# Optimization experiments

Measured on AMD Instinct MI355X. Metric: run time of the kernel, lower is better.

The kernel has to match this reference:

```python
import math
import jax, jax.numpy as jnp
from jax import lax

D_MODEL = 1024
BATCH = 4
SEQ = 8192
DEPTH = 4

GRID_W = 64
CTX_LEN = 256
HEAD_DIM = 64
MIX_WIDTH = D_MODEL
N_GROUPS = 4
GROUP_WIDTH = MIX_WIDTH // N_GROUPS
DIFF_HEADS = GROUP_WIDTH // HEAD_DIM
DIFF_QK_DIM = HEAD_DIM // 2
SWA_HEADS = GROUP_WIDTH // HEAD_DIM
SWA_KV_HEADS = 2
SWA_GROUP = SWA_HEADS // SWA_KV_HEADS
SWA_WINDOW = 128
SWA_BLOCK = 128
NA_HEADS = GROUP_WIDTH // HEAD_DIM
NA_ROWS_MAX = 8
NA_COLS = 16
SCONV_CH = GROUP_WIDTH
SCONV_WIDTH = 3
D_FF = 2816
FFN_CONV_WIDTH = 3
Q_BLOCK = 128
ROPE_THETA = 10000.0
EPS = 1e-6
NEG_INF = -1e30

A_Q = DIFF_HEADS * 2 * DIFF_QK_DIM
A_K = A_Q
A_V = DIFF_HEADS * HEAD_DIM
A_COLS = A_Q + A_K + A_V
B_Q = SWA_HEADS * HEAD_DIM
B_KV = SWA_KV_HEADS * HEAD_DIM
B_COLS = B_Q + 2 * B_KV
C_W = NA_HEADS * HEAD_DIM
C_COLS = 3 * C_W
D_COLS = 3 * SCONV_CH
IN_COLS = A_COLS + B_COLS + C_COLS + D_COLS


def rmsnorm(x, w):
    xf = x.astype(jnp.float32)
    y = xf * lax.rsqrt(jnp.mean(xf * xf, axis=-1, keepdims=True) + EPS)
    return (y * w.astype(jnp.float32)).astype(x.dtype)


def modulate(x, shift, scale):
    return x * (1.0 + scale) + shift


def dwconv3(x, w):
    xp = jnp.pad(x, ((0, 0), (1, 1), (0, 0)))
    return xp[:, :-2] * w[0] + xp[:, 1:-1] * w[1] + xp[:, 2:] * w[2]


def axial_rope_angles(n_tokens, dim):
    t = jnp.arange(n_tokens)
    rows = (t // GRID_W).astype(jnp.float32)
    cols = (t % GRID_W).astype(jnp.float32)
    quarter = dim // 4
    freqs = ROPE_THETA ** (-(jnp.arange(quarter, dtype=jnp.float32) / quarter))
    return rows[:, None] * freqs[None], cols[:, None] * freqs[None]


def _rot_half(x, ang):
    cos = jnp.cos(ang).astype(x.dtype)
    sin = jnp.sin(ang).astype(x.dtype)
    x1, x2 = jnp.split(x, 2, axis=-1)
    return jnp.concatenate([x1 * cos - x2 * sin, x2 * cos + x1 * sin], axis=-1)


def apply_axial_rope(x, ang_row, ang_col):
    half = x.shape[-1] // 2
    return jnp.concatenate([_rot_half(x[..., :half], ang_row), _rot_half(x[..., half:], ang_col)], axis=-1)


def merge_heads(o):
    b, h, s, d = o.shape
    return o.transpose(0, 2, 1, 3).reshape(b, s, h * d)


def diff_attention(h_l, h_c, lam_q1, lam_k1, lam_q2, lam_k2, subln_w, layer_idx, ang_row, ang_col, need_ctx):
    f32 = jnp.float32
    lambda_init = 0.8 - 0.6 * math.exp(-0.3 * layer_idx)
    lam = (jnp.exp(jnp.sum(lam_q1.astype(f32) * lam_k1.astype(f32)))
           - jnp.exp(jnp.sum(lam_q2.astype(f32) * lam_k2.astype(f32))) + lambda_init)
    scale = DIFF_QK_DIM ** -0.5

    def qkv(h):
        b, s, _ = h.shape
        q = h[..., :A_Q].reshape(b, s, DIFF_HEADS, 2, DIFF_QK_DIM).transpose(0, 2, 3, 1, 4)
        k = h[..., A_Q:A_Q + A_K].reshape(b, s, DIFF_HEADS, 2, DIFF_QK_DIM).transpose(0, 2, 3, 1, 4)
        v = h[..., A_Q + A_K:].reshape(b, s, DIFF_HEADS, HEAD_DIM).transpose(0, 2, 1, 3)
        return q, k, v

    def attend(q, k, v):
        s = jnp.einsum('bhiqd,bhikd->bhiqk', q, k).astype(f32) * scale
        p = jax.nn.softmax(s, axis=-1)
        w = (p[:, :, 0] - lam * p[:, :, 1]).astype(v.dtype)
        o = jnp.einsum('bhqk,bhkd->bhqd', w, v)
        return rmsnorm(o, subln_w) * (1.0 - lambda_init)

    ql, kl, vl = qkv(h_l)
    qc, kc, vc = qkv(h_c)
    ql = apply_axial_rope(ql, ang_row, ang_col)
    kl = apply_axial_rope(kl, ang_row, ang_col)
    k_all = jnp.concatenate([kl, kc], axis=3)
    v_all = jnp.concatenate([vl, vc], axis=2)
    b, h, _, s, d = ql.shape
    nb = s // Q_BLOCK
    qb = ql.reshape(b, h, 2, nb, Q_BLOCK, d).transpose(3, 0, 1, 2, 4, 5)
    ob = lax.map(lambda q: attend(q, k_all, v_all), qb)
    o_l = merge_heads(ob.transpose(1, 2, 0, 3, 4).reshape(b, h, s, HEAD_DIM))
    o_c = merge_heads(attend(qc, kc, vc)) if need_ctx else None
    return o_l, o_c


def window_gqa(h_l, h_c, sink, ang_row, ang_col, need_ctx):
    f32 = jnp.float32
    scale = HEAD_DIM ** -0.5
    sink_f = sink.astype(f32).reshape(SWA_KV_HEADS, SWA_GROUP)

    def qkv(h):
        b, s, _ = h.shape
        q = h[..., :B_Q].reshape(b, s, SWA_KV_HEADS, SWA_GROUP, HEAD_DIM).transpose(0, 2, 3, 1, 4)
        k = h[..., B_Q:B_Q + B_KV].reshape(b, s, SWA_KV_HEADS, HEAD_DIM).transpose(0, 2, 1, 3)
        v = h[..., B_Q + B_KV:].reshape(b, s, SWA_KV_HEADS, HEAD_DIM).transpose(0, 2, 1, 3)
        return q, k, v

    ql, kl, vl = qkv(h_l)
    qc, kc, vc = qkv(h_c)
    ql = apply_axial_rope(ql, ang_row, ang_col)
    kl = apply_axial_rope(kl, ang_row, ang_col)
    b, _, _, s, d = ql.shape
    n_ctx = kc.shape[2]
    nb = s // SWA_BLOCK
    pad = ((0, 0), (0, 0), (SWA_BLOCK, SWA_BLOCK), (0, 0))
    kp = jnp.pad(kl, pad).reshape(b, SWA_KV_HEADS, nb + 2, SWA_BLOCK, d)
    vp = jnp.pad(vl, pad).reshape(b, SWA_KV_HEADS, nb + 2, SWA_BLOCK, d)
    kband = jnp.concatenate([kp[:, :, 0:nb], kp[:, :, 1:nb + 1], kp[:, :, 2:nb + 2]], axis=3)
    vband = jnp.concatenate([vp[:, :, 0:nb], vp[:, :, 1:nb + 1], vp[:, :, 2:nb + 2]], axis=3)
    qb = ql.reshape(b, SWA_KV_HEADS, SWA_GROUP, nb, SWA_BLOCK, d)
    s_loc = jnp.einsum('bkgnqd,bknjd->bkgnqj', qb, kband).astype(f32) * scale
    blk = jnp.arange(nb)[:, None, None]
    qpos = blk * SWA_BLOCK + jnp.arange(SWA_BLOCK)[None, :, None]
    kpos = blk * SWA_BLOCK - SWA_BLOCK + jnp.arange(3 * SWA_BLOCK)[None, None, :]
    band = (jnp.abs(kpos - qpos) <= SWA_WINDOW) & (kpos >= 0) & (kpos < s)
    s_loc = jnp.where(band, s_loc, NEG_INF)
    s_ctx = jnp.einsum('bkgnqd,bkld->bkgnql', qb, kc).astype(f32) * scale
    s_snk = jnp.broadcast_to(sink_f[None, :, :, None, None, None], s_loc.shape[:-1] + (1,))
    p = jax.nn.softmax(jnp.concatenate([s_loc, s_ctx, s_snk], axis=-1), axis=-1)
    nk = 3 * SWA_BLOCK
    o = (jnp.einsum('bkgnqj,bknjd->bkgnqd', p[..., :nk].astype(vl.dtype), vband)
         + jnp.einsum('bkgnql,bkld->bkgnqd', p[..., nk:nk + n_ctx].astype(vl.dtype), vc))
    o_l = merge_heads(o.reshape(b, SWA_HEADS, s, d))
    o_c = None
    if need_ctx:
        sc = jnp.einsum('bkgqd,bkld->bkgql', qc, kc).astype(f32) * scale
        sc_snk = jnp.broadcast_to(sink_f[None, :, :, None, None], sc.shape[:-1] + (1,))
        pc = jax.nn.softmax(jnp.concatenate([sc, sc_snk], axis=-1), axis=-1)
        oc = jnp.einsum('bkgql,bkld->bkgqd', pc[..., :n_ctx].astype(vc.dtype), vc)
        o_c = merge_heads(oc.reshape(b, SWA_HEADS, n_ctx, d))
    return o_l, o_c


def neighborhood_attention(h_l, h_c, rpb, need_ctx):
    f32 = jnp.float32
    scale = HEAD_DIM ** -0.5

    def qkv(h):
        b, s, _ = h.shape
        q = h[..., :C_W].reshape(b, s, NA_HEADS, HEAD_DIM).transpose(0, 2, 1, 3)
        k = h[..., C_W:2 * C_W].reshape(b, s, NA_HEADS, HEAD_DIM).transpose(0, 2, 1, 3)
        v = h[..., 2 * C_W:].reshape(b, s, NA_HEADS, HEAD_DIM).transpose(0, 2, 1, 3)
        return q, k, v

    ql, kl, vl = qkv(h_l)
    qc, kc, vc = qkv(h_c)
    b, h, s, d = ql.shape
    n_ctx = kc.shape[2]
    rows = s // GRID_W
    kr = min(NA_ROWS_MAX, rows)
    qg = ql.reshape(b, h, rows, GRID_W, d)
    kg = kl.reshape(b, h, rows, GRID_W, d)
    vg = vl.reshape(b, h, rows, GRID_W, d)
    r = jnp.arange(rows)
    row_start = jnp.clip(r - kr // 2, 0, rows - kr)
    key_rows = row_start[:, None] + jnp.arange(kr)[None, :]
    krows = jnp.take(kg, key_rows, axis=2)
    vrows = jnp.take(vg, key_rows, axis=2)
    s_loc = jnp.einsum('bhrqd,bhrjcd->bhrqjc', qg, krows).astype(f32) * scale
    cq = jnp.arange(GRID_W)
    col_start = jnp.clip(cq - NA_COLS // 2, 0, GRID_W - NA_COLS)
    ck = jnp.arange(GRID_W)
    col_mask = (ck[None, :] >= col_start[:, None]) & (ck[None, :] < col_start[:, None] + NA_COLS)
    dr = key_rows - r[:, None]
    dc = jnp.clip(ck[None, :] - cq[:, None], -(NA_COLS - 1), NA_COLS - 1)
    bias = rpb[:, (dr + NA_ROWS_MAX - 1)[:, None, :, None], (dc + NA_COLS - 1)[None, :, None, :]]
    s_loc = jnp.where(col_mask[None, None, None, :, None, :], s_loc + bias[None].astype(f32), NEG_INF)
    s_loc = s_loc.reshape(b, h, rows, GRID_W, kr * GRID_W)
    s_ctx = jnp.einsum('bhrqd,bhld->bhrql', qg, kc).astype(f32) * scale
    p = jax.nn.softmax(jnp.concatenate([s_loc, s_ctx], axis=-1), axis=-1)
    nk = kr * GRID_W
    p_loc = p[..., :nk].reshape(b, h, rows, GRID_W, kr, GRID_W).astype(vl.dtype)
    o = (jnp.einsum('bhrqjc,bhrjcd->bhrqd', p_loc, vrows)
         + jnp.einsum('bhrql,bhld->bhrqd', p[..., nk:].astype(vl.dtype), vc))
    o_l = merge_heads(o.reshape(b, h, s, d))
    o_c = None
    if need_ctx:
        sc = jnp.einsum('bhqd,bhkd->bhqk', qc, kc).astype(f32) * scale
        pc = jax.nn.softmax(sc, axis=-1).astype(vc.dtype)
        o_c = merge_heads(jnp.einsum('bhqk,bhkd->bhqd', pc, vc))
    return o_l, o_c


def short_conv_mixer(h_l, h_c, conv_w, need_ctx):
    def run(h):
        bg = h[..., :SCONV_CH]
        cg = h[..., SCONV_CH:2 * SCONV_CH]
        xi = h[..., 2 * SCONV_CH:]
        return bg * dwconv3(cg * xi, conv_w)
    o_l = run(h_l)
    o_c = run(h_c) if need_ctx else None
    return o_l, o_c


def conv_ffn(h, w_up, conv_w, conv_b, w_down):
    u = dwconv3(h @ w_up, conv_w) + conv_b
    g, v = jnp.split(u, 2, axis=-1)
    return (jax.nn.silu(g) * v) @ w_down


def setup_inputs(seed: int = 0) -> dict:
    key = jax.random.key(seed)
# ... rest of the reference not shown
```

## Files before the change

kernel.hip:

```cpp
#include <hip/hip_runtime.h>
#include <hip/hip_cooperative_groups.h>
#include <cstdio>
#include <cstdint>
namespace cg = cooperative_groups;

#ifndef MK_MULTI
#define MK_MULTI 0
#endif

#ifndef REP_IN
#define REP_IN 1
#endif
#ifndef REP_UP
#define REP_UP 1
#endif
#ifndef REP_A
#define REP_A 1
#endif
#ifndef REP_OD
#define REP_OD 1
#endif
#ifndef REP_P
#define REP_P 1
#endif
// ... 37 lines not shown
__device__ __forceinline__ unsigned cvt_pk_bf16(float lo, float hi) { pg8_f32x2 v = {lo, hi}; pg8_bf16x2 b = __builtin_convertvector(v, pg8_bf16x2); return __builtin_bit_cast(unsigned, b); }
typedef unsigned u32x2 __attribute__((ext_vector_type(2)));

struct OneUnit {
    Unit u;
    __device__ __forceinline__ bool next(int i, Unit& o) const { if (i != 0) return false; o = u; return true; }
    __device__ __forceinline__ void a_ready(const Unit&) const {}
    __device__ __forceinline__ void done(const Unit&) const {}
};

struct EpiInProj {
    static constexpr bool PERM = true, AFTER_DRAIN = false;
    bf16_t* H; const float* tabA; const float* tabB;
    __device__ __forceinline__ void operator()(const f32x4 (&acc)[2][2][4][2], const Unit& u, int wr, int wc, int fr, int fq) const {
        const int pn = u.pn; const bool latent = u.pm < 128;
        const float scale = (pn == 0) ? 0.17677669529663687f * 1.4426950408889634f : ((pn == 3 || pn == 5) ? 0.125f * 1.4426950408889634f : 1.0f);
#pragma unroll
        for (int bj = 0; bj < 2; ++bj) {
            int mode = (pn == 0 || pn == 1) ? 1 : ((pn == 3 || (pn == 4 && bj == 0)) ? 2 : 0);
            if (!latent) mode = 0;
#ifdef TEST_NOROPE
            mode = 0;
#endif
#pragma unroll
            for (int ai = 0; ai < 2; ++ai)
#pragma unroll
                for (int m = 0; m < 4; ++m) {
                    const int r = u.pm * BM + ai * HALF + wr * 64 + m * 16 + fr;
                    f32x4 v0 = acc[ai][bj][m][0], v1 = acc[ai][bj][m][1];
                    if (mode != 0) {
                        const int t = r & 8191, trow = t >> 6, tcol = t & 63;
                        const float* tp;
                        if (mode == 1) { const int pos = (fq < 2) ? trow : tcol; tp = tabA + (pos * 8 + 4 * (fq & 1)) * 2; }
                        else { const int pos = (wc & 1) ? tcol : trow; tp = tabB + (pos * 16 + 4 * fq) * 2; }
                        const f32x4 cs0 = *(const f32x4*)tp, cs1 = *(const f32x4*)(tp + 4);
                        const float c0 = cs0[0], s0 = cs0[1], c1 = cs0[2], s1 = cs0[3], c2 = cs1[0], s2 = cs1[1], c3 = cs1[2], s3 = cs1[3];
                        f32x4 a = v0, b = v1;
                        v0[0] = a[0] * c0 - b[0] * s0; v1[0] = b[0] * c0 + a[0] * s0;
                        v0[1] = a[1] * c1 - b[1] * s1; v1[1] = b[1] * c1 + a[1] * s1;
                        v0[2] = a[2] * c2 - b[2] * s2; v1[2] = b[2] * c2 + a[2] * s2;
                        v0[3] = a[3] * c3 - b[3] * s3; v1[3] = b[3] * c3 + a[3] * s3;
                    }
                    v0 = v0 * scale; v1 = v1 * scale;
                    bf16_t* rowp = H + (size_t)r * 2816 + pn * BM + bj * HALF + wc * 32 + 8 * fq;
                    u32x4 w; w.x = cvt_pk_bf16(v0[0], v0[1]); w.y = cvt_pk_bf16(v0[2], v0[3]); w.z = cvt_pk_bf16(v1[0], v1[1]); w.w = cvt_pk_bf16(v1[2], v1[3]);
                    *(u32x4*)rowp = w;
                }
        }
    }
};

struct EpiRes {
    static constexpr bool PERM = false, AFTER_DRAIN = false;
    const float* baseL; const float* baseC; float* outL; float* outC; const float* modl; int goff;
    __device__ __forceinline__ void operator()(const f32x4 (&acc)[2][2][4][2], const Unit& u, int wr, int wc, int fr, int fq) const {
        const bool ctx = u.pm >= 128; const int slot = ctx ? 4 : (u.pm >> 5);
        const int row0 = (ctx ? (u.pm - 128) : u.pm) * BM + wr * 64 + fr;
        const float* bp = ctx ? baseC : baseL; float* op = ctx ? outC : outL;
        const int col0 = u.pn * BM + wc * 32 + 4 * fq;
        f32x4 gv[2][2];
#pragma unroll
        for (int bj = 0; bj < 2; ++bj)
#pragma unroll
            for (int n = 0; n < 2; ++n) gv[bj][n] = *(const f32x4*)(modl + slot * 6144 + goff + col0 + bj * HALF + n * 16);
#pragma unroll
        for (int ai = 0; ai < 2; ++ai)
#pragma unroll
            for (int m = 0; m < 4; ++m) {
                const size_t off = (size_t)(row0 + ai * HALF + m * 16) * 1024 + col0;
#pragma unroll
                for (int bj = 0; bj < 2; ++bj)
#pragma unroll
                    for (int n = 0; n < 2; ++n) {
                        const f32x4 bs = *(const f32x4*)(bp + off + bj * HALF + n * 16);
                        *(f32x4*)(op + off + bj * HALF + n * 16) = bs + gv[bj][n] * acc[ai][bj][m][n];
                    }
                asm volatile("" ::: "memory");
            }
    }
};

struct EpiSlab {
    static constexpr bool PERM = false, AFTER_DRAIN = false;
    float* slab; const float* gate;
    __device__ __forceinline__ void operator()(const f32x4 (&acc)[2][2][4][2], const Unit& u, int wr, int wc, int fr, int fq) const {
        const int row0 = u.pm * BM + wr * 64 + fr, col0 = u.pn * BM + wc * 32 + 4 * fq;
#pragma unroll
        for (int bj = 0; bj < 2; ++bj)
#pragma unroll
            for (int n = 0; n < 2; ++n) {
                const f32x4 gv = *(const f32x4*)(gate + col0 + bj * HALF + n * 16);
#pragma unroll
                for (int ai = 0; ai < 2; ++ai)
#pragma unroll
                    for (int m = 0; m < 4; ++m)
                        *(f32x4*)(slab + (size_t)(row0 + ai * HALF + m * 16) * 1024 + col0 + bj * HALF + n * 16) = gv * acc[ai][bj][m][n];
            }
    }
};

struct EpiUpConv {
    static constexpr bool PERM = false, AFTER_DRAIN = true;
    bf16_t* ACT; const float* cw; const float* cb;
    static constexpr int TP = 520;
    __device__ __forceinline__ void fused(f32x4 (&acc)[2][2][4][2], const Unit& u, int wr, int wc, int fr, int fq, PG8_LAS unsigned char* lds, int wid, int lane) const {
#pragma unroll
        for (int ai = 0; ai < 2; ++ai)
#pragma unroll
            for (int m = 0; m < 4; ++m) {
                const int row = ai * HALF + wr * 64 + m * 16 + fr;
#pragma unroll
                for (int bj = 0; bj < 2; ++bj)
#pragma unroll
                    for (int n = 0; n < 2; ++n) {
                        const f32x4 v = acc[ai][bj][m][n]; u32x2 w; w.x = cvt_pk_bf16(v[0], v[1]); w.y = cvt_pk_bf16(v[2], v[3]);
                        *(PG8_LAS u32x2*)(lds + row * TP + (bj * HALF + wc * 32 + n * 16 + 4 * fq) * 2) = w;
                    }
            }
        const int tid = wid * 64 + lane, ch = tid & 15;
        const int gcol = u.pn * 128 + ch * 8;
        float wg[3][8], wv[3][8], bg[8], bv[8];
#pragma unroll
        for (int k = 0; k < 3; ++k) {
            const f32x4 a0 = *(const f32x4*)(cw + k * 5632 + gcol), a1 = *(const f32x4*)(cw + k * 5632 + gcol + 4);
            const f32x4 b0 = *(const f32x4*)(cw + k * 5632 + 2816 + gcol), b1 = *(const f32x4*)(cw + k * 5632 + 2816 + gcol + 4);
#pragma unroll
            for (int e = 0; e < 4; ++e) { wg[k][e] = a0[e]; wg[k][4 + e] = a1[e]; wv[k][e] = b0[e]; wv[k][4 + e] = b1[e]; }
        }
// ... 129 lines not shown
        if (!has_next) break;
#pragma unroll
        for (int a = 0; a < 2; ++a)
#pragma unroll
            for (int b = 0; b < 2; ++b)
#pragma unroll
                for (int m = 0; m < 4; ++m)
#pragma unroll
                    for (int n = 0; n < 2; ++n) acc[a][b][m][n] = (f32x4){0.f, 0.f, 0.f, 0.f};
        cur = nxt; cA = nA; cB = nB; ++ui;
        if constexpr (ALIGN_EPI) { if (wr == 1) PG8_BAR; }
    }
    PG8_WAIT_V(0);
    if constexpr (!ALIGN_EPI) { if (wr == 0) PG8_BAR; }
    PG8_BAR;
    if constexpr (Epi::AFTER_DRAIN) { E.fused(acc, cur, wr, wc, fr, fq, lds, wid, lane); S.done(cur); }
#undef PG8_SA
#undef PG8_SB
#undef PG8_STAGE
#undef PG8_LDA
#undef PG8_LDB
#undef PG8_MMA
#undef PG8_WAIT_V
#undef PG8_WAIT_L
#undef PG8_BAR
#undef PG8_SCHED
}
}
#define LAS __attribute__((address_space(3)))
typedef unsigned short bf16_t;
typedef short bf16x8 __attribute__((ext_vector_type(8)));
typedef short s16x4 __attribute__((ext_vector_type(4)));
typedef float f32x4 __attribute__((ext_vector_type(4)));
typedef float f32x16 __attribute__((ext_vector_type(16)));
typedef unsigned u32x4 __attribute__((ext_vector_type(4)));
typedef unsigned u32x2 __attribute__((ext_vector_type(2)));

constexpr int DM = 1024, NB = 4, SEQ = 8192, DEPTH = 4, CTXL = 256;
constexpr int ML = NB * SEQ, MC = NB * CTXL, MT = ML + MC;
constexpr int INC = 2816, DFF = 2816, UPC = 5632;
constexpr int NMX_L = NB * 33, NMX_ALL = NB * 33 + 5;
constexpr float LOG2E = 1.4426950408889634f;

constexpr size_t MiB = 1u << 20;
constexpr size_t WS_MOD = 1 * MiB;
constexpr size_t WS_MODP = 2 * MiB;
constexpr size_t WS_TAB = 10 * MiB;
constexpr size_t WS_XC = 11 * MiB;
constexpr size_t WS_W = 16 * MiB;
constexpr size_t W_LAYER = 24 * MiB, W_OUT_OFF = (size_t)2816 * 1024 * 2, W_UP_OFF = W_OUT_OFF + (size_t)1024 * 1024 * 2, W_DN_OFF = W_UP_OFF + (size_t)5632 * 1024 * 2;
constexpr size_t WS_XN = 112 * MiB;
constexpr size_t WS_O = 182 * MiB;
constexpr size_t WS_H = 248 * MiB;
constexpr size_t WS_END = WS_H + (size_t)MT * 2816 * 2;
static_assert(W_DN_OFF + (size_t)1024 * 2816 * 2 <= W_LAYER, "weights per layer");
static_assert(WS_XN + (size_t)NMX_ALL * 256 * 1024 * 2 <= WS_O && WS_O + (size_t)MT * 1024 * 2 <= WS_H && WS_END <= 512 * MiB, "ws map");

constexpr int RING_BYTES = 135168;
constexpr int LDS_BYTES = 147456;

__device__ __forceinline__ unsigned pkbf(float lo, float hi) { return pg8::cvt_pk_bf16(lo, hi); }
__device__ __forceinline__ float bflo(unsigned w) { return __uint_as_float(w << 16); }
__device__ __forceinline__ float bfhi(unsigned w) { return __uint_as_float(w & 0xffff0000u); }
__device__ __forceinline__ float dpp_add(float v, const int ctrl_sel) {
    int m;
    if (ctrl_sel == 0) m = __builtin_amdgcn_update_dpp(0, __float_as_int(v), 0xB1, 0xF, 0xF, true);
    else if (ctrl_sel == 1) m = __builtin_amdgcn_update_dpp(0, __float_as_int(v), 0x4E, 0xF, 0xF, true);
    else if (ctrl_sel == 2) m = __builtin_amdgcn_update_dpp(0, __float_as_int(v), 0x124, 0xF, 0xF, true);
    else m = __builtin_amdgcn_update_dpp(0, __float_as_int(v), 0x128, 0xF, 0xF, true);
    return v + __int_as_float(m);
}
__device__ __forceinline__ float wave_sum(float v, int lane) {
    v = dpp_add(v, 0); v = dpp_add(v, 1); v = dpp_add(v, 2); v = dpp_add(v, 3);
    v += __int_as_float(__builtin_amdgcn_ds_bpermute((lane ^ 16) << 2, __float_as_int(v)));
    auto rr = __builtin_amdgcn_permlane32_swap(__float_as_uint(v), __float_as_uint(v), false, false);
    return __uint_as_float(rr[0]) + __uint_as_float(rr[1]);
}
__device__ __forceinline__ float xhalf_max(float v) { auto rr = __builtin_amdgcn_permlane32_swap(__float_as_uint(v), __float_as_uint(v), false, false); return fmaxf(__uint_as_float(rr[0]), __uint_as_float(rr[1])); }
__device__ __forceinline__ float xhalf_sum(float v) { auto rr = __builtin_amdgcn_permlane32_swap(__float_as_uint(v), __float_as_uint(v), false, false); return __uint_as_float(rr[0]) + __uint_as_float(rr[1]); }

namespace att {
constexpr int KP = 144, VP = 136;
constexpr int L_KS = 0, L_VT = 64 * KP, L_RPB = L_VT + 64 * VP, L_END = L_RPB + 2048;
__device__ __forceinline__ int crow(int r, int h) { return (r & 3) + 8 * (r >> 2) + 4 * h; }

struct TileRegs { u32x4 k, v; };
__device__ __forceinline__ void tile_gload(TileRegs& R, const bf16_t* H, int krow, int kcol, int vcol, int tid) {
    const int key = tid >> 3, ch = tid & 7;
    const bf16_t* p = H + (size_t)(krow + key) * INC;
    R.k = *(const u32x4*)(p + kcol + 8 * ch); R.v = *(const u32x4*)(p + vcol + 8 * ch);
}
__device__ __forceinline__ void tile_swrite(const TileRegs& R, LAS unsigned char* lds, int tid) {
    const int key = tid >> 3, ch = tid & 7;
    *(LAS u32x4*)(lds + L_KS + key * KP + ch * 16) = R.k;
    LAS unsigned short* vt = (LAS unsigned short*)(lds + L_VT);
#pragma unroll
    for (int j = 0; j < 4; ++j) { const unsigned w = R.v[j]; vt[(8 * ch + 2 * j) * (VP / 2) + key] = (unsigned short)(w & 0xffffu); vt[(8 * ch + 2 * j + 1) * (VP / 2) + key] = (unsigned short)(w >> 16); }
}
template <int KS0, int NKS>
__device__ __forceinline__ f32x16 qk_block(const LAS unsigned char* lds, int kb, int r32, int hh, const bf16x8 (&qf)[4]) {
    f32x16 s = {0.f, 0.f, 0.f, 0.f, 0.f, 0.f, 0.f, 0.f, 0.f, 0.f, 0.f, 0.f, 0.f, 0.f, 0.f, 0.f};
#pragma unroll
    for (int ks = KS0; ks < KS0 + NKS; ++ks) {
        const bf16x8 kf = *(const LAS bf16x8*)(lds + L_KS + (kb * 32 + r32) * KP + ks * 32 + hh * 16);
        s = __builtin_amdgcn_mfma_f32_32x32x16_bf16(kf, qf[ks], s, 0, 0, 0);
    }
    return s;
}
__device__ __forceinline__ void softmax_pv(f32x16 (&s)[2], float& m, float& l, f32x16 (&O)[2], const LAS unsigned char* lds, int r32, int hh) {
// ... 450 lines not shown
    if (*flag != 0u) return true;
    const float il = 1.f / lsum;
#pragma unroll
    for (int r = 0; r < 16; ++r) { O[0][r] *= il; O[1][r] *= il; }
    store_o(O, Ob + (size_t)qrow * DM + ocol, hh);
    return false;
}
}
__device__ __forceinline__ float silu_f(float v) { return v / (1.f + __expf(-v)); }

__device__ __forceinline__ int wrow_map(int type, int n) {
    if (type == 1) {
        const bool ropeA = n < 512, ropeB = (n >= 768 && n < 1152);
        if (!ropeA && !ropeB) return n;
        int p = n & 31;
        if (ropeA) { const int blk = p >> 3; p = (blk == 1) ? p + 8 : ((blk == 2) ? p - 8 : p); }
        const int nn = p >> 4, r = p & 15;
        return (n & ~31) + 8 * (r >> 2) + 4 * nn + (r & 3);
    }
    if (type == 2) { const int half = (n >= 2816) ? 1 : 0; const int j = n - half * 2816; return (j >> 7) * 256 + half * 128 + (j & 127); }
    return n;
}
__device__ __forceinline__ void transpose_item(const float* W, int K, int N, bf16_t* WT, int type, LAS float* scr, int item, int lane) {
    const int nblk = N / 64, kb = item / nblk, nb = item - kb * nblk, k0 = 64 * kb, n0 = 64 * nb;
    const int lr = lane >> 4, lc = (lane & 15) * 4;
#pragma unroll 8
    for (int i = 0; i < 16; ++i) {
        const int kk = 4 * i + lr;
        const f32x4 v = *(const f32x4*)(W + (size_t)(k0 + kk) * N + n0 + lc);
        LAS float* d = scr + kk * 65 + lc; d[0] = v[0]; d[1] = v[1]; d[2] = v[2]; d[3] = v[3];
    }
    asm volatile("s_waitcnt lgkmcnt(0)" ::: "memory");
    const int c = lane & 7;
#pragma unroll
    for (int j = 0; j < 8; ++j) {
        const int n = (lane >> 3) + 8 * j; const LAS float* s = scr + (8 * c) * 65 + n;
        u32x4 o; o.x = pkbf(s[0 * 65], s[1 * 65]); o.y = pkbf(s[2 * 65], s[3 * 65]); o.z = pkbf(s[4 * 65], s[5 * 65]); o.w = pkbf(s[6 * 65], s[7 * 65]);
        *(u32x4*)(WT + (size_t)wrow_map(type, n0 + n) * K + k0 + 8 * c) = o;
    }
    asm volatile("s_waitcnt lgkmcnt(0)" ::: "memory");
}

__device__ __forceinline__ void sincos_f(float x, float& c, float& s) {
    const float k = rintf(x * 0.636619772f);
    float r = fmaf(-k, 1.57079625129699707031f, x); r = fmaf(-k, 7.54978941586159635335e-08f, r);
    const float r2 = r * r;
    const float sr = r * (1.f + r2 * (-1.f / 6 + r2 * (1.f / 120 + r2 * (-1.f / 5040 + r2 * (1.f / 362880)))));
    const float cr = 1.f + r2 * (-0.5f + r2 * (1.f / 24 + r2 * (-1.f / 720 + r2 * (1.f / 40320 + r2 * (-1.f / 3628800)))));
    const int q = ((int)k) & 3;
    s = (q == 0) ? sr : (q == 1) ? cr : (q == 2) ? -sr : -cr;
    c = (q == 0) ? cr : (q == 1) ? -sr : (q == 2) ? -cr : sr;
}

__device__ __forceinline__ void norm_mod_row(const float* src, const float* nw, const float* sh, const float* sc, bf16_t* dst, int lane, const float* slab = nullptr, int nslab = 0, float* xout = nullptr) {
    u32x2* o8 = (u32x2*)dst + lane;
    if (src == nullptr) {
#pragma unroll
        for (int j = 0; j < 4; ++j) o8[64 * j] = (u32x2){0u, 0u};
        return;
    }
    const f32x4* xr = (const f32x4*)src + lane;
    f32x4 v[4]; float s = 0.f;
#pragma unroll
    for (int j = 0; j < 4; ++j) v[j] = xr[64 * j];
    for (int p = 0; p < nslab; ++p) {
        const f32x4* sr = (const f32x4*)(slab + (size_t)p * 1024 * 1024) + lane;
#pragma unroll
        for (int j = 0; j < 4; ++j) v[j] += sr[64 * j];
    }
    if (xout != nullptr) {
#pragma unroll
        for (int j = 0; j < 4; ++j) ((f32x4*)xout + lane)[64 * j] = v[j];
    }
#pragma unroll
    for (int j = 0; j < 4; ++j) s += (v[j][0] * v[j][0] + v[j][1] * v[j][1]) + (v[j][2] * v[j][2] + v[j][3] * v[j][3]);
    const float rstd = rsqrtf(wave_sum(s, lane) * (1.f / 1024.f) + 1e-6f);
#pragma unroll
    for (int j = 0; j < 4; ++j) {
        const int k = 4 * (64 * j + lane);
        const f32x4 w = *(const f32x4*)(nw + k), a = *(const f32x4*)(sc + k), d = *(const f32x4*)(sh + k);
        f32x4 y;
#pragma unroll
        for (int e = 0; e < 4; ++e) y[e] = (v[j][e] * rstd * w[e]) * (1.f + a[e]) + d[e];
        u32x2 p; p.x = pkbf(y[0], y[1]); p.y = pkbf(y[2], y[3]);
        o8[64 * j] = p;
    }
}

#define XB_TMO      128
#define XB_XCNT(j)  (256  + 64 * (j))
#define XB_XSUB(j)  (1280 + 64 * (j))
#define XB_XGEN(j)  (2304 + 64 * (j))
#define XB_TOP      3328
#define XB_TOPGEN   3392
#define XCD_BAR_WORDS 3456
#define XB_SPIN_CAP (1u << 18)

__device__ __forceinline__ unsigned xb_ld(unsigned* p)              { return __hip_atomic_load(p, __ATOMIC_RELAXED, __HIP_MEMORY_SCOPE_AGENT); }
__device__ __forceinline__ unsigned xb_add(unsigned* p, unsigned v) { return __hip_atomic_fetch_add(p, v, __ATOMIC_RELAXED, __HIP_MEMORY_SCOPE_AGENT); }
__device__ __forceinline__ unsigned xb_xcc_id() { return (unsigned)__builtin_amdgcn_s_getreg((3 << 11) | 20) & 0xFu; }
#define XB_SPIN(cond, bar) do { unsigned _sp = 0; while (cond) { __builtin_amdgcn_s_sleep(1); \
    if ((++_sp & 255u) == 0u) { if (xb_ld(&(bar)[XB_TMO])) break; if (_sp > XB_SPIN_CAP) { atomicAdd(&(bar)[XB_TMO], 1u); break; } } } } while (0)

struct XcdBarrier {
    unsigned* bar; unsigned x;
    volatile LAS unsigned* st;
};

__device__ __forceinline__ XcdBarrier xcd_barrier_post(unsigned* bar, volatile LAS unsigned* st) {
    XcdBarrier b; b.bar = bar; b.x = xb_xcc_id(); b.st = st;
    if (threadIdx.x == 0) (void)xb_add(&bar[XB_XCNT(b.x)], 1u);
    return b;
}
__device__ __forceinline__ void xcd_barrier_complete(unsigned* bar, unsigned x, unsigned& nloc, unsigned& nx) {
    const unsigned G = gridDim.x * gridDim.y * gridDim.z;
    unsigned sum, cnt, mine, sp = 0u;
    for (;;) {
// ... 10 lines not shown
__device__ __forceinline__ void xcd_barrier(const XcdBarrier& b) {
    asm volatile("s_waitcnt vmcnt(0)" ::: "memory");
    __syncthreads();
    if (threadIdx.x == 0) {
        unsigned* bar = b.bar;
        __builtin_amdgcn_s_waitcnt(0);
        unsigned nloc = b.st[0], nx = b.st[1];
        if (nloc == 0u) { xcd_barrier_complete(bar, b.x, nloc, nx); b.st[0] = nloc; b.st[1] = nx; }
        const unsigned old = xb_add(&bar[XB_XSUB(b.x)], 1u);
        const unsigned gen = old / nloc;
        if (old + 1u == (gen + 1u) * nloc) {
            __builtin_amdgcn_fence(__ATOMIC_RELEASE, "agent");
            asm volatile("s_waitcnt vmcnt(0)" ::: "memory");
            const unsigned og = xb_add(&bar[XB_TOP], 1u);
            const unsigned tg = og / nx;
            if (og + 1u == (tg + 1u) * nx) xb_add(&bar[XB_TOPGEN], 1u);
            else XB_SPIN(xb_ld(&bar[XB_TOPGEN]) == tg, bar);
            __builtin_amdgcn_fence(__ATOMIC_ACQUIRE, "agent");
            xb_add(&bar[XB_XGEN(b.x)], 1u);
            asm volatile("s_waitcnt vmcnt(0)" ::: "memory");
        } else {
            XB_SPIN(xb_ld(&bar[XB_XGEN(b.x)]) == gen, bar);
            __builtin_amdgcn_fence(__ATOMIC_ACQUIRE, "agent");
            asm volatile("s_waitcnt vmcnt(0)" ::: "memory");
        }
    }
    __syncthreads();
}

struct Args { const float* in[23]; float* out; unsigned char* ws; int ph_lo, ph_hi, coop, pad; };
typedef const __attribute__((address_space(4))) Args* KArgs;
__device__ __forceinline__ KArgs kargs() { KArgs p = (KArgs)__builtin_amdgcn_kernarg_segment_ptr(); asm volatile("" : "+s"(p)); return p; }
constexpr int N_PHASES = 2 + 7 * DEPTH + 1;

__global__ void __launch_bounds__(512, 2) fwd_kernel(Args a) {
    extern __shared__ __attribute__((aligned(16))) unsigned char lds_raw[];
    LAS unsigned char* lds = (LAS unsigned char*)lds_raw;
    volatile LAS unsigned* bar_st = (volatile LAS unsigned*)(lds + RING_BYTES + 64);
    if (threadIdx.x < 2) bar_st[threadIdx.x] = 0u;
    __syncthreads();
    if (kargs()->coop) (void)xcd_barrier_post((unsigned*)kargs()->ws, bar_st);
    const int ph_lo = kargs()->ph_lo, ph_hi = kargs()->ph_hi;
    for (int ph = ph_lo; ph < ph_hi; ++ph) {
        KArgs ka = kargs();
        const int tid = pg8_ltid(), lane = tid & 63, wave = __builtin_amdgcn_readfirstlane(tid >> 6);
        int G = gridDim.x, bx = blockIdx.x; asm volatile("" : "+s"(G), "+s"(bx));
        const int vcu = (G % 8 == 0) ? (bx % 8) * (G / 8) + bx / 8 : bx;
        const int gw = vcu * 8 + wave, NGW = G * 8;
        unsigned char* ws = ka->ws;
        float* MOD = (float*)(ws + WS_MOD); float* MODP = (float*)(ws + WS_MODP);
        float* tabA = (float*)(ws + WS_TAB); float* tabB = tabA + 128 * 8 * 2;
        float* XCA = (float*)(ws + WS_XC); float* XCB = (float*)(ws + WS_MODP);
        bf16_t* XN = (bf16_t*)(ws + WS_XN); bf16_t* Ob = (bf16_t*)(ws + WS_O); bf16_t* Hb = (bf16_t*)(ws + WS_H); bf16_t* ACT = Hb;
        float* XL = ka->out;
        if (ph == 0) {
          {
            const float* w_mod = ka->in[6]; const float* c_in = ka->in[1]; const float* cctx_in = ka->in[3];
            for (int it = gw; it < 1536; it += NGW) {
                const int ks = it & 15, cgp = (it >> 4) % 24, l = it / 384;
                const int n0 = cgp * 256 + lane * 4;
                f32x4 acc[5];
#pragma unroll
                for (int s = 0; s < 5; ++s) acc[s] = (f32x4){0.f, 0.f, 0.f, 0.f};
                const float* wp = w_mod + ((size_t)l * 1024 + ks * 64) * 6144 + n0;
                for (int kk = 0; kk < 64; ++kk) {
                    const int k = ks * 64 + kk;
                    const f32x4 w = *(const f32x4*)(wp + (size_t)kk * 6144);
#pragma unroll
                    for (int s = 0; s < 4; ++s) acc[s] += silu_f(c_in[s * 1024 + k]) * w;
                    acc[4] += silu_f(cctx_in[k]) * w;
                }
#pragma unroll
                for (int s = 0; s < 5; ++s) *(f32x4*)(MODP + ((size_t)(ks * 4 + l) * 5 + s) * 6144 + n0) = acc[s];
            }
            LAS float* scr = (LAS float*)(lds + wave * 16768);
            for (int it = gw; it < 4 * 3072; it += NGW) {
                const int l = it / 3072; int r = it - l * 3072;
                unsigned char* wl = ws + WS_W + (size_t)l * W_LAYER;
                if (r < 704) { transpose_item(ka->in[8] + (size_t)l * 1024 * 2816, 1024, 2816, (bf16_t*)wl, 1, scr, r, lane); continue; } r -= 704;
                if (r < 256) { transpose_item(ka->in[9] + (size_t)l * 1024 * 1024, 1024, 1024, (bf16_t*)(wl + W_OUT_OFF), 0, scr, r, lane); continue; } r -= 256;
                if (r < 1408) { transpose_item(ka->in[18] + (size_t)l * 1024 * 5632, 1024, 5632, (bf16_t*)(wl + W_UP_OFF), 2, scr, r, lane); continue; } r -= 1408;
                transpose_item(ka->in[21] + (size_t)l * 2816 * 1024, 2816, 1024, (bf16_t*)(wl + W_DN_OFF), 0, scr, r, lane);
            }
            for (int idx = vcu * 512 + tid; idx < 3072; idx += G * 512) {
                int pos, i; float e;
                if (idx < 1024) { pos = idx >> 3; i = idx & 7; e = (float)i * 0.125f; } else { const int j = idx - 1024; pos = j >> 4; i = j & 15; e = (float)i * 0.0625f; }
                const float freq = exp2f(-e * 13.287712379549449f);
                const float ang = (float)pos * freq;
                float cc, ss; sincos_f(ang, cc, ss);
                float* tp = (idx < 1024) ? (tabA + idx * 2) : (tabB + (idx - 1024) * 2);
                tp[0] = cc; tp[1] = ss;
            }
          }
        } else if (ph == 1) {
            const float* b_mod = ka->in[7];
            for (int idx = vcu * 512 + tid; idx < 4 * 5 * 6144; idx += G * 512) {
                const int l = idx / 30720, n = idx % 6144;
                float s = b_mod[l * 6144 + n];
#pragma unroll
                for (int ks = 0; ks < 16; ++ks) s += MODP[(size_t)ks * 122880 + idx];
                MOD[idx] = s;
            }
        } else if (ph == N_PHASES - 1) {
            const float* fw = ka->in[22];
            for (int m = gw; m < ML; m += NGW) {
                f32x4* xr = (f32x4*)(XL + (size_t)m * DM) + lane;
                f32x4 v[4]; float s = 0.f;
#pragma unroll
                for (int j = 0; j < 4; ++j) { v[j] = xr[64 * j]; s += (v[j][0] * v[j][0] + v[j][1] * v[j][1]) + (v[j][2] * v[j][2] + v[j][3] * v[j][3]); }
                const float rstd = rsqrtf(wave_sum(s, lane) * (1.f / 1024.f) + 1e-6f);
#pragma unroll
                for (int j = 0; j < 4; ++j) { const f32x4 w = *(const f32x4*)(fw + 4 * (64 * j + lane)); xr[64 * j] = v[j] * rstd * w; }
            }
        } else {
            const int l = (ph - 2) / 7, k = (ph - 2) % 7;
            const bool need_ctx = l < DEPTH - 1;
            const float* modl = MOD + (size_t)l * 5 * 6144;
            unsigned char* wl = ws + WS_W + (size_t)l * W_LAYER;
            const float* srcL = (l == 0) ? ka->in[0] : XL;
            if (k == 0) {
                const float* nw = ka->in[4] + l * 1024;
                for (int m = gw; m < MT; m += NGW) {
                    const bool lat = m < ML; const int slot = lat ? (m >> 13) : 4;
                    if (lat) norm_mod_row(srcL + (size_t)m * DM, nw, modl + slot * 6144, modl + slot * 6144 + 1024, XN + (size_t)m * DM, lane);
                    else {
                        const size_t ro = (size_t)(m - ML) * DM;
                        norm_mod_row((l == 0 ? ka->in[2] : (const float*)XCB) + ro, nw, modl + slot * 6144, modl + slot * 6144 + 1024, XN + (size_t)m * DM, lane,
                                     (const float*)Ob + ro, (l == 0) ? 0 : 11, XCA + ro);
                    }
                }
            } else if (k == 1) {
                pg8::Gemm g{XN, (const bf16_t*)wl, MT, INC, DM, DM}; pg8::StaticOrder S; S.init(MT, INC, G, bx);
                pg8::EpiInProj E{Hb, tabA, tabB};
#ifndef DIS_IN
                pg8::gemm_phase<pg8::EpiInProj, pg8::StaticOrder, true, true>(lds, g, S, E);
#endif
            } else if (k == 2) {
                float lam, ofac;
                {
                    float d1 = 0.f, d2 = 0.f;
                    for (int i = 0; i < 32; ++i) { d1 += ka->in[10][l * 32 + i] * ka->in[11][l * 32 + i]; d2 += ka->in[12][l * 32 + i] * ka->in[13][l * 32 + i]; }
                    const float li = 0.8f - 0.6f * expf(-0.3f * (float)l);
                    lam = expf(d1) - expf(d2) + li;
                    lam = __uint_as_float(__builtin_amdgcn_readfirstlane(__float_as_uint(lam))); ofac = __uint_as_float(__builtin_amdgcn_readfirstlane(__float_as_uint(li)));
                }
                const float* subw = ka->in[14] + l * 64; const float* sink_l = ka->in[15] + l * 4; const float* rpb_l = ka->in[16] + (size_t)l * 4 * 465;
#ifndef DIS_A
                for (int u = vcu; u < 512 + (need_ctx ? 16 : 0); u += G) {
                    const bool cq = u >= 512; const int bh = cq ? (u - 512) : (u >> 5);
                    att::unit_A(cq, lds, Hb, Ob, bh >> 2, bh & 3, u & 31, lam, ofac, subw);
                }
#endif
#ifndef DIS_B
                for (int u = vcu; u < 1024 + (need_ctx ? 32 : 0); u += G) {
                    int mode, ub, uh, ublk; bool redo = true;
                    if (u < 512) { mode = 1; ub = u >> 7; uh = (u >> 6) & 1; ublk = u & 63; redo = att::unit_BC_fast<1>(lds, Hb, Ob, ub, uh, ublk, sink_l, rpb_l); }
                    else if (u < 1024) { const int v = u - 512; mode = 2; ub = v >> 7; uh = (v >> 5) & 3; ublk = v & 31; redo = att::unit_BC_fast<2>(lds, Hb, Ob, ub, uh, ublk, sink_l, rpb_l); }
                    else { const int v = u - 1024, bh = v & 15; if (v < 16) { mode = 3; ub = bh >> 2; uh = (bh >> 1) & 1; ublk = bh & 1; } else { mode = 4; ub = bh >> 2; uh = bh & 3; ublk = 0; } }
                    if (redo) att::unit_BC(mode, lds, Hb, Ob, ub, uh, ublk, sink_l, rpb_l);
                }
#endif
                {
                    const float* cwl = ka->in[17] + (size_t)l * 3 * 256;
                    const int rows = need_ctx ? MT : ML;
                    const int c0 = (tid & 31) * 8;
                    float w0[8], w1[8], w2[8];
#pragma unroll
                    for (int e = 0; e < 8; ++e) { w0[e] = cwl[c0 + e]; w1[e] = cwl[256 + c0 + e]; w2[e] = cwl[512 + c0 + e]; }
                    for (int idx = vcu * 512 + tid; idx < rows * 32; idx += G * 512) {
                        const int row = idx >> 5;
                        int t, len; if (row < ML) { t = row & 8191; len = SEQ; } else { t = (row - ML) & 255; len = CTXL; }
                        const bf16_t* hp = Hb + (size_t)row * INC + 2048 + c0;
                        const u32x4 bg = *(const u32x4*)hp, cg1 = *(const u32x4*)(hp + 256), xi1 = *(const u32x4*)(hp + 512);
                        u32x4 cg0 = {0u, 0u, 0u, 0u}, xi0 = cg0, cg2 = cg0, xi2 = cg0;
                        if (t > 0) { cg0 = *(const u32x4*)(hp - INC + 256); xi0 = *(const u32x4*)(hp - INC + 512); }
                        if (t < len - 1) { cg2 = *(const u32x4*)(hp + INC + 256); xi2 = *(const u32x4*)(hp + INC + 512); }
                        u32x4 ow;
#pragma unroll
                        for (int e = 0; e < 4; ++e) {
                            const float ylo = w0[2 * e] * bflo(cg0[e]) * bflo(xi0[e]) + w1[2 * e] * bflo(cg1[e]) * bflo(xi1[e]) + w2[2 * e] * bflo(cg2[e]) * bflo(xi2[e]);
                            const float yhi = w0[2 * e + 1] * bfhi(cg0[e]) * bfhi(xi0[e]) + w1[2 * e + 1] * bfhi(cg1[e]) * bfhi(xi1[e]) + w2[2 * e + 1] * bfhi(cg2[e]) * bfhi(xi2[e]);
                            ow[e] = pkbf(bflo(bg[e]) * ylo, bfhi(bg[e]) * yhi);
                        }
                        *(u32x4*)(Ob + (size_t)row * DM + 768 + c0) = ow;
                    }
                }
                __syncthreads();
            } else if (k == 4) {
                const float* nw = ka->in[5] + l * 1024;
                const int nrows = (need_ctx ? NMX_ALL : NMX_L) * 256;
                for (int e = gw; e < nrows; e += NGW) {
                    const int pm = e >> 8, j = e & 255;
                    int t, slot; const float* base; int len;
                    if (pm < NMX_L) { const int s = pm / 33, ti = pm - s * 33; t = 254 * ti - 1 + j; len = SEQ; slot = s; base = XL + (size_t)s * SEQ * DM; }
                    else { const int p = 254 * (pm - NMX_L) - 1 + j; const int sq = (p < 0) ? 0 : p / 257, r = p - sq * 257; t = (p >= 0 && p < 1029 && r != 0) ? (r - 1) : -1; len = CTXL; slot = 4; base = XCA + (size_t)sq * CTXL * DM; }
                    const bool ok = (t >= 0 && t < len);
                    const float* src = ok ? (base + (size_t)t * DM) : nullptr;
                    if (pm < NMX_L || !ok) norm_mod_row(src, nw, modl + slot * 6144 + 3072, modl + slot * 6144 + 4096, XN + (size_t)e * DM, lane);
                    else {
                        const size_t ro = (size_t)(src - XCA);
                        norm_mod_row(src, nw, modl + slot * 6144 + 3072, modl + slot * 6144 + 4096, XN + (size_t)e * DM, lane, (const float*)Hb + ro, 4, XCB + ro);
                    }
                }
            } else if (k == 5) {
                const int nM = need_ctx ? NMX_ALL : NMX_L;
                pg8::Gemm g{XN, (const bf16_t*)(wl + W_UP_OFF), nM * 256, UPC, DM, DM}; pg8::StaticOrder S; S.init(nM * 256, UPC, G, bx);
                pg8::EpiUpConv E{ACT, ka->in[19] + (size_t)l * 3 * UPC, ka->in[20] + (size_t)l * UPC};
                pg8::OneUnit one;
#ifndef DIS_UP
                for (int i = 0; S.next(i, one.u); ++i) pg8::gemm_phase<pg8::EpiUpConv, pg8::OneUnit, false, true>(lds, g, one, E);
#endif
            } else {
                const bool isout = (k == 3); const int KK = isout ? DM : DFF;
                const bf16_t* Ap = isout ? (const bf16_t*)Ob : (const bf16_t*)ACT; const bf16_t* Bp = (const bf16_t*)(wl + (isout ? W_OUT_OFF : W_DN_OFF));
                {
                    pg8::Gemm g{Ap, Bp, ML, DM, KK, KK}; pg8::StaticOrder S; S.init(ML, DM, G, bx);
                    pg8::EpiRes E{isout ? srcL : (const float*)XL, nullptr, XL, nullptr, modl, isout ? 2048 : 5120};
#ifndef DIS_OUT
                    pg8::gemm_phase<pg8::EpiRes, pg8::StaticOrder, true, true>(lds, g, S, E);
#endif
                }
                if (need_ctx) {
                    const int P = isout ? 4 : 11, klen = KK / P;
                    for (int su = bx; su < 16 * P; su += G) {
                        const int tile = su / P, part = su - tile * P;
                        pg8::Gemm gs{Ap + (size_t)ML * KK + part * klen, Bp + part * klen, MC, DM, klen, KK};
                        pg8::OneUnit one; one.u.pm = tile >> 2; one.u.pn = tile & 3;
                        pg8::EpiSlab EA{(isout ? (float*)Hb : (float*)Ob) + (size_t)part * 1024 * 1024, modl + 4 * 6144 + (isout ? 2048 : 5120)};
                        pg8::gemm_phase<pg8::EpiSlab, pg8::OneUnit, false, true>(lds, gs, one, EA);
                    }
                }
            }
        }
        if (ph + 1 < ph_hi && kargs()->coop) {
            if (kargs()->coop == 2) cg::this_grid().sync();
            else { XcdBarrier b; b.bar = (unsigned*)kargs()->ws; b.x = xb_xcc_id(); b.st = bar_st; xcd_barrier(b); }
        }
    }
}

extern "C" void kernel_launch(void* const* d_in, const int* in_sizes, int n_in, void* d_out, int out_size, void* d_ws, size_t ws_size, hipStream_t stream) {
    static int grid = 0;
    if (grid == 0) {
        if (n_in != 23 || out_size != ML * DM || ws_size < WS_END) { fprintf(stderr, "kernel_launch: unexpected shapes (n_in %d out %d ws %zu need %zu)\n", n_in, out_size, ws_size, (size_t)WS_END); grid = -1; return; }
        int dev = 0, cus = 0, per_cu = 0;
        if (hipGetDevice(&dev) != hipSuccess || hipDeviceGetAttribute(&cus, hipDeviceAttributeMultiprocessorCount, dev) != hipSuccess) { grid = -1; return; }
        if (hipFuncSetAttribute((const void*)fwd_kernel, hipFuncAttributeMaxDynamicSharedMemorySize, LDS_BYTES) != hipSuccess) { fprintf(stderr, "kernel_launch: hipFuncSetAttribute failed\n"); grid = -1; return; }
        if (hipOccupancyMaxActiveBlocksPerMultiprocessor(&per_cu, (const void*)fwd_kernel, 512, LDS_BYTES) != hipSuccess || per_cu < 1) fprintf(stderr, "kernel_launch: occupancy query says %d\n", per_cu);
        (void)hipGetLastError();
        grid = cus;
    }
    if (grid < 0) return;
    Args a{};
    for (int i = 0; i < 23; ++i) a.in[i] = (const float*)d_in[i];
    a.out = (float*)d_out; a.ws = (unsigned char*)d_ws;
#if MK_MULTI
    for (int ph = 0; ph < N_PHASES; ++ph) {
        a.ph_lo = ph; a.ph_hi = ph + 1; a.coop = 0;
        hipLaunchKernelGGL(fwd_kernel, dim3(grid), dim3(512), LDS_BYTES, stream, a);
    }
#else
    a.ph_lo = 0; a.ph_hi = N_PHASES; a.coop = 1;
    if (hipMemsetAsync(d_ws, 0, 16384, stream) != hipSuccess) { fprintf(stderr, "kernel_launch: memset failed\n"); return; }
    void* args[] = {&a};
    hipError_t e = hipLaunchCooperativeKernel((const void*)fwd_kernel, dim3(grid), dim3(512), args, LDS_BYTES, stream);
    if (e != hipSuccess) fprintf(stderr, "cooperative launch failed: %s (grid %d)\n", hipGetErrorString(e), grid);
#endif
}
```

Measured before the change: 7.114 ms.

## Store latent residual stream in bf16 instead of fp32 between phases

The latent residual stream moves from fp32 in the output buffer to a new bf16 workspace buffer. The GEMM residual epilogues now read and write bf16, and the norm/modulate prologues and the final RMSNorm read bf16 and widen it to fp32. This roughly halves the residual read/write traffic across every out-projection, down-projection and norm phase. The cost is accumulating rounding error in the residual stream over the layers.

Measured after the change: 6.947 ms. 1.02x faster.

```diff
diff --git a/kernel.hip b/kernel.hip
--- a/kernel.hip
+++ b/kernel.hip
@@ -113,17 +113,17 @@
 
 struct EpiRes {
     static constexpr bool PERM = false, AFTER_DRAIN = false;
-    const float* baseL; const float* baseC; float* outL; float* outC; const float* modl; int goff;
+    const float* base32; const bf16_t* base16; bf16_t* out16; const float* modl; int goff;
     __device__ __forceinline__ void operator()(const f32x4 (&acc)[2][2][4][2], const Unit& u, int wr, int wc, int fr, int fq) const {
-        const bool ctx = u.pm >= 128; const int slot = ctx ? 4 : (u.pm >> 5);
-        const int row0 = (ctx ? (u.pm - 128) : u.pm) * BM + wr * 64 + fr;
-        const float* bp = ctx ? baseC : baseL; float* op = ctx ? outC : outL;
+        const int slot = u.pm >> 5;
+        const int row0 = u.pm * BM + wr * 64 + fr;
         const int col0 = u.pn * BM + wc * 32 + 4 * fq;
         f32x4 gv[2][2];
 #pragma unroll
         for (int bj = 0; bj < 2; ++bj)
 #pragma unroll
             for (int n = 0; n < 2; ++n) gv[bj][n] = *(const f32x4*)(modl + slot * 6144 + goff + col0 + bj * HALF + n * 16);
+        const bool f32in = (base32 != nullptr);
 #pragma unroll
         for (int ai = 0; ai < 2; ++ai)
 #pragma unroll
@@ -133,8 +133,12 @@
                 for (int bj = 0; bj < 2; ++bj)
 #pragma unroll
                     for (int n = 0; n < 2; ++n) {
-                        const f32x4 bs = *(const f32x4*)(bp + off + bj * HALF + n * 16);
-                        *(f32x4*)(op + off + bj * HALF + n * 16) = bs + gv[bj][n] * acc[ai][bj][m][n];
+                        f32x4 bs;
+                        if (f32in) bs = *(const f32x4*)(base32 + off + bj * HALF + n * 16);
+                        else { const u32x2 w = *(const u32x2*)(base16 + off + bj * HALF + n * 16); bs = (f32x4){__uint_as_float(w.x << 16), __uint_as_float(w.x & 0xffff0000u), __uint_as_float(w.y << 16), __uint_as_float(w.y & 0xffff0000u)}; }
+                        const f32x4 o = bs + gv[bj][n] * acc[ai][bj][m][n];
+                        u32x2 ow; ow.x = cvt_pk_bf16(o[0], o[1]); ow.y = cvt_pk_bf16(o[2], o[3]);
+                        *(u32x2*)(out16 + off + bj * HALF + n * 16) = ow;
                     }
                 asm volatile("" ::: "memory");
             }
@@ -370,9 +374,10 @@
 constexpr size_t WS_XN = 112 * MiB;
 constexpr size_t WS_O = 182 * MiB;
 constexpr size_t WS_H = 248 * MiB;
-constexpr size_t WS_END = WS_H + (size_t)MT * 2816 * 2;
+constexpr size_t WS_XB = 430 * MiB;
+constexpr size_t WS_END = WS_XB + (size_t)ML * 1024 * 2;
 static_assert(W_DN_OFF + (size_t)1024 * 2816 * 2 <= W_LAYER, "weights per layer");
-static_assert(WS_XN + (size_t)NMX_ALL * 256 * 1024 * 2 <= WS_O && WS_O + (size_t)MT * 1024 * 2 <= WS_H && WS_END <= 512 * MiB, "ws map");
+static_assert(WS_XN + (size_t)NMX_ALL * 256 * 1024 * 2 <= WS_O && WS_O + (size_t)MT * 1024 * 2 <= WS_H && WS_H + (size_t)MT * 2816 * 2 <= WS_XB && WS_END <= 512 * MiB, "ws map");
 
 constexpr int RING_BYTES = 135168;
 constexpr int LDS_BYTES = 147456;
@@ -929,7 +934,7 @@
     c = (q == 0) ? cr : (q == 1) ? -sr : (q == 2) ? -cr : sr;
 }
 
-__device__ __forceinline__ void norm_mod_row(const float* src, const float* nw, const float* sh, const float* sc, bf16_t* dst, int lane, const float* slab = nullptr, int nslab = 0, float* xout = nullptr) {
+__device__ __forceinline__ void norm_mod_row(const float* src, const float* nw, const float* sh, const float* sc, bf16_t* dst, int lane, const float* slab = nullptr, int nslab = 0, float* xout = nullptr, bool src16 = false) {
     u32x2* o8 = (u32x2*)dst + lane;
     if (src == nullptr) {
 #pragma unroll
@@ -938,8 +943,14 @@
     }
     const f32x4* xr = (const f32x4*)src + lane;
     f32x4 v[4]; float s = 0.f;
-#pragma unroll
-    for (int j = 0; j < 4; ++j) v[j] = xr[64 * j];
+    if (src16) {
+        const u32x2* xh = (const u32x2*)src + lane;
+#pragma unroll
+        for (int j = 0; j < 4; ++j) { const u32x2 w = xh[64 * j]; v[j] = (f32x4){bflo(w.x), bfhi(w.x), bflo(w.y), bfhi(w.y)}; }
+    } else {
+#pragma unroll
+        for (int j = 0; j < 4; ++j) v[j] = xr[64 * j];
+    }
     for (int p = 0; p < nslab; ++p) {
         const f32x4* sr = (const f32x4*)(slab + (size_t)p * 1024 * 1024) + lane;
 #pragma unroll
@@ -1056,7 +1067,7 @@
         float* tabA = (float*)(ws + WS_TAB); float* tabB = tabA + 128 * 8 * 2;
         float* XCA = (float*)(ws + WS_XC); float* XCB = (float*)(ws + WS_MODP);
         bf16_t* XN = (bf16_t*)(ws + WS_XN); bf16_t* Ob = (bf16_t*)(ws + WS_O); bf16_t* Hb = (bf16_t*)(ws + WS_H); bf16_t* ACT = Hb;
-        float* XL = ka->out;
+        float* XL = ka->out; bf16_t* XB = (bf16_t*)(ws + WS_XB);
         if (ph == 0) {
           {
             const float* w_mod = ka->in[6]; const float* c_in = ka->in[1]; const float* cctx_in = ka->in[3];
@@ -1108,10 +1119,10 @@
         } else if (ph == N_PHASES - 1) {
             const float* fw = ka->in[22];
             for (int m = gw; m < ML; m += NGW) {
-                f32x4* xr = (f32x4*)(XL + (size_t)m * DM) + lane;
+                const u32x2* xh = (const u32x2*)(XB + (size_t)m * DM) + lane; f32x4* xr = (f32x4*)(XL + (size_t)m * DM) + lane;
                 f32x4 v[4]; float s = 0.f;
 #pragma unroll
-                for (int j = 0; j < 4; ++j) { v[j] = xr[64 * j]; s += (v[j][0] * v[j][0] + v[j][1] * v[j][1]) + (v[j][2] * v[j][2] + v[j][3] * v[j][3]); }
+                for (int j = 0; j < 4; ++j) { const u32x2 w = xh[64 * j]; v[j] = (f32x4){bflo(w.x), bfhi(w.x), bflo(w.y), bfhi(w.y)}; s += (v[j][0] * v[j][0] + v[j][1] * v[j][1]) + (v[j][2] * v[j][2] + v[j][3] * v[j][3]); }
                 const float rstd = rsqrtf(wave_sum(s, lane) * (1.f / 1024.f) + 1e-6f);
 #pragma unroll
                 for (int j = 0; j < 4; ++j) { const f32x4 w = *(const f32x4*)(fw + 4 * (64 * j + lane)); xr[64 * j] = v[j] * rstd * w; }
@@ -1121,12 +1132,12 @@
             const bool need_ctx = l < DEPTH - 1;
             const float* modl = MOD + (size_t)l * 5 * 6144;
             unsigned char* wl = ws + WS_W + (size_t)l * W_LAYER;
-            const float* srcL = (l == 0) ? ka->in[0] : XL;
             if (k == 0) {
                 const float* nw = ka->in[4] + l * 1024;
                 for (int m = gw; m < MT; m += NGW) {
                     const bool lat = m < ML; const int slot = lat ? (m >> 13) : 4;
-                    if (lat) norm_mod_row(srcL + (size_t)m * DM, nw, modl + slot * 6144, modl + slot * 6144 + 1024, XN + (size_t)m * DM, lane);
+                    if (lat) { if (l == 0) norm_mod_row(ka->in[0] + (size_t)m * DM, nw, modl + slot * 6144, modl + slot * 6144 + 1024, XN + (size_t)m * DM, lane);
+                               else norm_mod_row((const float*)(XB + (size_t)m * DM), nw, modl + slot * 6144, modl + slot * 6144 + 1024, XN + (size_t)m * DM, lane, nullptr, 0, nullptr, true); }
                     else {
                         const size_t ro = (size_t)(m - ML) * DM;
                         norm_mod_row((l == 0 ? ka->in[2] : (const float*)XCB) + ro, nw, modl + slot * 6144, modl + slot * 6144 + 1024, XN + (size_t)m * DM, lane,
@@ -1196,11 +1207,11 @@
                 for (int e = gw; e < nrows; e += NGW) {
                     const int pm = e >> 8, j = e & 255;
                     int t, slot; const float* base; int len;
-                    if (pm < NMX_L) { const int s = pm / 33, ti = pm - s * 33; t = 254 * ti - 1 + j; len = SEQ; slot = s; base = XL + (size_t)s * SEQ * DM; }
+                    if (pm < NMX_L) { const int s = pm / 33, ti = pm - s * 33; t = 254 * ti - 1 + j; len = SEQ; slot = s; base = nullptr; }
                     else { const int p = 254 * (pm - NMX_L) - 1 + j; const int sq = (p < 0) ? 0 : p / 257, r = p - sq * 257; t = (p >= 0 && p < 1029 && r != 0) ? (r - 1) : -1; len = CTXL; slot = 4; base = XCA + (size_t)sq * CTXL * DM; }
                     const bool ok = (t >= 0 && t < len);
-                    const float* src = ok ? (base + (size_t)t * DM) : nullptr;
-                    if (pm < NMX_L || !ok) norm_mod_row(src, nw, modl + slot * 6144 + 3072, modl + slot * 6144 + 4096, XN + (size_t)e * DM, lane);
+                    const float* src = ok ? ((pm < NMX_L) ? (const float*)(XB + ((size_t)slot * SEQ + t) * DM) : (base + (size_t)t * DM)) : nullptr;
+                    if (pm < NMX_L || !ok) norm_mod_row(src, nw, modl + slot * 6144 + 3072, modl + slot * 6144 + 4096, XN + (size_t)e * DM, lane, nullptr, 0, nullptr, pm < NMX_L);
                     else {
                         const size_t ro = (size_t)(src - XCA);
                         norm_mod_row(src, nw, modl + slot * 6144 + 3072, modl + slot * 6144 + 4096, XN + (size_t)e * DM, lane, (const float*)Hb + ro, 4, XCB + ro);
@@ -1219,7 +1230,7 @@
                 const bf16_t* Ap = isout ? (const bf16_t*)Ob : (const bf16_t*)ACT; const bf16_t* Bp = (const bf16_t*)(wl + (isout ? W_OUT_OFF : W_DN_OFF));
                 {
                     pg8::Gemm g{Ap, Bp, ML, DM, KK, KK}; pg8::StaticOrder S; S.init(ML, DM, G, bx);
-                    pg8::EpiRes E{isout ? srcL : (const float*)XL, nullptr, XL, nullptr, modl, isout ? 2048 : 5120};
+                    pg8::EpiRes E{(isout && l == 0) ? ka->in[0] : (const float*)nullptr, XB, XB, modl, isout ? 2048 : 5120};
 #ifndef DIS_OUT
                     pg8::gemm_phase<pg8::EpiRes, pg8::StaticOrder, true, true>(lds, g, S, E);
 #endif
```
